# Optimization experiments

Hardware: AMD Instinct MI355X
Metric: run time of the kernel (lower is better)

## Reference

```python
import jax, jax.numpy as jnp
from jax import lax

D_MODEL = 4096
BATCH = 1
SEQ = 16384
DEPTH = 1

MIX_WIDTH = D_MODEL
POOL_WIDTH = D_MODEL // 4
POOL_WINDOWS = (2, 4, 8, 16)
POOL_GROUPS = len(POOL_WINDOWS)
POOL_GROUP_DIM = POOL_WIDTH // POOL_GROUPS
HEAD_DIM = 128
N_HEADS = (MIX_WIDTH - POOL_WIDTH) // HEAD_DIM
N_KV = 4
HPG = N_HEADS // N_KV
KV_WIDTH = N_KV * HEAD_DIM
ROT_DIM = HEAD_DIM // 4
ROPE_THETA = 500000.0
CMP_LEN = 32
CMP_STRIDE = 16
CMP_HIDDEN = 256
SLC_LEN = 64
SLC_TOPK = 16
WIN = 512
Q_BLOCK = 128
D_FF = 11008
CONV_W = 3
PLE_DIM = 256
EPS = 1e-6
NEG = -1e30
BIG = 1e9
OFF_Q = POOL_WIDTH
OFF_KV = OFF_Q + N_HEADS * HEAD_DIM
OFF_G = OFF_KV + 6 * KV_WIDTH
IN_WIDTH = OFF_G + 3 * N_HEADS


def rms_norm(x, w):
    xf = x.astype(jnp.float32)
    y = xf * lax.rsqrt(jnp.mean(xf * xf, axis=-1, keepdims=True) + EPS)
    return (y * w.astype(jnp.float32)).astype(x.dtype)


def rope_partial(x, pos):
    half = ROT_DIM // 2
    inv = ROPE_THETA ** (-jnp.arange(0, ROT_DIM, 2, dtype=jnp.float32) / ROT_DIM)
    ang = pos.astype(jnp.float32)[..., None] * inv
    cos = jnp.cos(ang)[:, :, None, :].astype(x.dtype)
    sin = jnp.sin(ang)[:, :, None, :].astype(x.dtype)
    x1 = x[..., :half]
    x2 = x[..., half:ROT_DIM]
    return jnp.concatenate([x1 * cos - x2 * sin, x2 * cos + x1 * sin, x[..., ROT_DIM:]], axis=-1)


def masked_softmax(s, mask):
    s = jnp.where(mask, s.astype(jnp.float32), NEG)
    return jax.nn.softmax(s, axis=-1) * mask.astype(jnp.float32)


def pool_mixer(u, w_pool, scale):
    B, S, _ = u.shape
    ug = u.reshape(B, S, POOL_GROUPS, POOL_GROUP_DIM).astype(jnp.float32)
    t1 = jnp.arange(1, S + 1, dtype=jnp.float32)
    outs = []
    for gi, w in enumerate(POOL_WINDOWS):
        ch = ug[:, :, gi]
        c = jnp.cumsum(ch, axis=1)
        prev = jnp.pad(c, ((0, 0), (w, 0), (0, 0)))[:, :S]
        cnt = jnp.minimum(t1, float(w))[None, :, None]
        outs.append((c - prev) / cnt - ch)
    m = jnp.stack(outs, axis=2).astype(u.dtype)
    y = jnp.einsum("bsgc,gcd->bsgd", m, w_pool).reshape(B, S, POOL_WIDTH)
    return y * scale


def compress_blocks(kv, pos_emb, w1, w2):
    B, S = kv.shape[:2]
    n_cmp = (S - CMP_LEN) // CMP_STRIDE + 1
    idx = jnp.arange(n_cmp)[:, None] * CMP_STRIDE + jnp.arange(CMP_LEN)[None, :]
    blocks = kv[:, idx] + pos_emb[None, None, :, None, :]
    blocks = blocks.transpose(0, 1, 3, 2, 4).reshape(B, n_cmp, N_KV, CMP_LEN * HEAD_DIM)
    return jax.nn.gelu(blocks @ w1) @ w2


def nsa_attention(q, k_cmp, v_cmp, k_slc, v_slc, k_win, v_win, gates):
    B, S = q.shape[:2]
    n_cmp = k_cmp.shape[1]
    n_slc = S // SLC_LEN
    topk = min(SLC_TOPK, n_slc)
    r = SLC_LEN // CMP_STRIDE
    c = CMP_LEN // CMP_STRIDE
    scale = HEAD_DIM ** -0.5
    cmp_end = jnp.arange(n_cmp) * CMP_STRIDE + CMP_LEN - 1
    kb = k_slc.reshape(B, n_slc, SLC_LEN, N_KV, HEAD_DIM).transpose(0, 3, 1, 2, 4)
    vb = v_slc.reshape(B, n_slc, SLC_LEN, N_KV, HEAD_DIM).transpose(0, 3, 1, 2, 4)
    kw = jnp.pad(k_win, ((0, 0), (WIN, 0), (0, 0), (0, 0)))
    vw = jnp.pad(v_win, ((0, 0), (WIN, 0), (0, 0), (0, 0)))
    bi = jnp.arange(B)[:, None, None, None]
    gi = jnp.arange(N_KV)[None, :, None, None]
    blk_ids = jnp.arange(n_slc)
    pad_imp = r * n_slc + 4 - n_cmp

    def block(qb):
        s0 = qb * Q_BLOCK
        t = s0 + jnp.arange(Q_BLOCK)
        qx = lax.dynamic_slice_in_dim(q, s0, Q_BLOCK, axis=1).reshape(B, Q_BLOCK, N_KV, HPG, HEAD_DIM)
        s_c = jnp.einsum("bqghd,bngd->bghqn", qx, k_cmp) * scale
        p_c = masked_softmax(s_c, cmp_end[None, :] <= t[:, None])
        o_c = jnp.einsum("bghqn,bngd->bqghd", p_c.astype(v_cmp.dtype), v_cmp)
        imp = jnp.pad(p_c.sum(axis=2), ((0, 0), (0, 0), (0, 0), (0, pad_imp)))
        imp_slc = jnp.zeros(imp.shape[:3] + (n_slc,), jnp.float32)
        for m in range(r):
            for n in range(c):
                o = m + n
                imp_slc = imp_slc + imp[..., o:o + r * n_slc:r]
        cur = (t // SLC_LEN)[:, None]
        jj = blk_ids[None, :]
        forced = (jj == 0) | (jj == cur) | (jj == cur - 1)
        sel = jnp.where(jj > cur, NEG, jnp.where(forced, BIG, imp_slc))
        _, idx = lax.top_k(sel, topk)
        ks = kb[bi, gi, idx].reshape(B, N_KV, Q_BLOCK, topk * SLC_LEN, HEAD_DIM)
        vs = vb[bi, gi, idx].reshape(B, N_KV, Q_BLOCK, topk * SLC_LEN, HEAD_DIM)
        kpos = (idx[..., None] * SLC_LEN + jnp.arange(SLC_LEN)).reshape(B, N_KV, 1, Q_BLOCK, topk * SLC_LEN)
        s_s = jnp.einsum("bqghd,bgqkd->bghqk", qx, ks) * scale
        p_s = masked_softmax(s_s, kpos <= t[None, None, None, :, None])
        o_s = jnp.einsum("bghqk,bgqkd->bqghd", p_s.astype(vs.dtype), vs)
        kband = lax.dynamic_slice_in_dim(kw, s0, WIN + Q_BLOCK, axis=1)
        vband = lax.dynamic_slice_in_dim(vw, s0, WIN + Q_BLOCK, axis=1)
        kp = s0 - WIN + jnp.arange(WIN + Q_BLOCK)
        m_w = (kp[None, :] <= t[:, None]) & (kp[None, :] > t[:, None] - WIN) & (kp[None, :] >= 0)
        s_w = jnp.einsum("bqghd,bkgd->bghqk", qx, kband) * scale
        p_w = masked_softmax(s_w, m_w)
        o_w = jnp.einsum("bghqk,bkgd->bqghd", p_w.astype(vband.dtype), vband)
        g = lax.dynamic_slice_in_dim(gates, s0, Q_BLOCK, axis=1)
        shp = (B, Q_BLOCK, N_HEADS, HEAD_DIM)
        out = (g[..., 0:1] * o_c.reshape(shp) + g[..., 1:2] * o_s.reshape(shp)
               + g[..., 2:3] * o_w.reshape(shp))
        return out.reshape(B, Q_BLOCK, N_HEADS * HEAD_DIM)

    out = lax.map(block, jnp.arange(S // Q_BLOCK))
    return out.transpose(1, 0, 2, 3).reshape(B, S, N_HEADS * HEAD_DIM)


def causal_dwconv(a, w, b):
    S = a.shape[1]
    ap = jnp.pad(a, ((0, 0), (CONV_W - 1, 0), (0, 0)))
    y = b
    for k in range(CONV_W):
        y = y + ap[:, k:k + S] * w[k]
    return y


def setup_inputs(seed: int = 0) -> dict:
    key = jax.random.key(seed)
    ks = jax.random.split(key, 32)

    def nrm(k, shape, s):
        return jax.random.normal(k, shape, jnp.float32) * s

    def gain(k, shape):
        return 1.0 + 0.02 * jax.random.normal(k, shape, jnp.float32)

    L = DEPTH
    return {
        "x": nrm(ks[0], (BATCH, SEQ, D_MODEL), 1.0),
        "p": nrm(ks[1], (DEPTH, BATCH, SEQ, PLE_DIM), 1.0),
        "positions": jnp.broadcast_to(jnp.arange(SEQ, dtype=jnp.int32)[None, :], (BATCH, SEQ)),
        "norm1_w": gain(ks[2], (L, D_MODEL)),
        "w_in": nrm(ks[3], (L, D_MODEL, IN_WIDTH), D_MODEL ** -0.5),
        "w_pool": nrm(ks[4], (L, POOL_GROUPS, POOL_GROUP_DIM, POOL_GROUP_DIM), POOL_GROUP_DIM ** -0.5),
        "pool_scale": gain(ks[5], (L, POOL_WIDTH)),
        "q_norm_w": gain(ks[6], (L, HEAD_DIM)),
        "k_norm_cmp_w": gain(ks[7], (L, HEAD_DIM)),
        "k_norm_slc_w": gain(ks[8], (L, HEAD_DIM)),
        "k_norm_win_w": gain(ks[9], (L, HEAD_DIM)),
        "cmp_pos_k": nrm(ks[10], (L, CMP_LEN, HEAD_DIM), 0.02),
        "cmp_pos_v": nrm(ks[11], (L, CMP_LEN, HEAD_DIM), 0.02),
        "cmp_k_w1": nrm(ks[12], (L, CMP_LEN * HEAD_DIM, CMP_HIDDEN), (CMP_LEN * HEAD_DIM) ** -0.5),
        "cmp_k_w2": nrm(ks[13], (L, CMP_HIDDEN, HEAD_DIM), CMP_HIDDEN ** -0.5),
        "cmp_v_w1": nrm(ks[14], (L, CMP_LEN * HEAD_DIM, CMP_HIDDEN), (CMP_LEN * HEAD_DIM) ** -0.5),
        "cmp_v_w2": nrm(ks[15], (L, CMP_HIDDEN, HEAD_DIM), CMP_HIDDEN ** -0.5),
        "w_o": nrm(ks[16], (L, MIX_WIDTH, D_MODEL), MIX_WIDTH ** -0.5),
        "norm2_w": gain(ks[17], (L, D_MODEL)),
        "w_ffn_in": nrm(ks[18], (L, D_MODEL, 2 * D_FF), D_MODEL ** -0.5),
        "conv_w": nrm(ks[19], (L, CONV_W, D_FF), CONV_W ** -0.5),
        "conv_b": nrm(ks[20], (L, D_FF), 0.01),
        "w_ffn_out": nrm(ks[21], (L, D_FF, D_MODEL), D_FF ** -0.5),
        "w_ple_proj": nrm(ks[22], (L, PLE_DIM, D_MODEL), PLE_DIM ** -0.5),
        "ple_norm_w": gain(ks[23], (L, D_MODEL)),
        "ple_gate_norm_w": gain(ks[24], (L, D_MODEL)),
        "w_ple_gate": nrm(ks[25], (L, D_MODEL, D_MODEL), D_MODEL ** -0.5),
    }


def reference(x, p, positions, norm1_w, w_in, w_pool, pool_scale, q_norm_w, k_norm_cmp_w, k_norm_slc_w,
              k_norm_win_w, cmp_pos_k, cmp_pos_v, cmp_k_w1, cmp_k_w2, cmp_v_w1, cmp_v_w2, w_o, norm2_w,
              w_ffn_in, conv_w, conv_b, w_ffn_out, w_ple_proj, ple_norm_w, ple_gate_norm_w, w_ple_gate):
    B, S, _ = x.shape
    n_cmp = (S - CMP_LEN) // CMP_STRIDE + 1
    cmp_end = jnp.arange(n_cmp) * CMP_STRIDE + CMP_LEN - 1
    pos_cmp = positions[:, cmp_end]
    h = x
    for i in range(DEPTH):
        xn = rms_norm(h, norm1_w[i])
        z = xn @ w_in[i]

        def kv(j):
            return z[..., OFF_KV + j * KV_WIDTH:OFF_KV + (j + 1) * KV_WIDTH].reshape(B, S, N_KV, HEAD_DIM)

        u = z[..., :POOL_WIDTH]
        q = z[..., OFF_Q:OFF_KV].reshape(B, S, N_HEADS, HEAD_DIM)
        q = rope_partial(rms_norm(q, q_norm_w[i]), positions)
        kc = compress_blocks(kv(0), cmp_pos_k[i], cmp_k_w1[i], cmp_k_w2[i])
        kc = rope_partial(rms_norm(kc, k_norm_cmp_w[i]), pos_cmp)
        vc = compress_blocks(kv(1), cmp_pos_v[i], cmp_v_w1[i], cmp_v_w2[i])
        k_s = rope_partial(rms_norm(kv(2), k_norm_slc_w[i]), positions)
        v_s = kv(3)
        k_w = rope_partial(rms_norm(kv(4), k_norm_win_w[i]), positions)
        v_w = kv(5)
        gates = jax.nn.sigmoid(z[..., OFF_G:].astype(jnp.float32)).astype(x.dtype).reshape(B, S, N_HEADS, 3)
        o_attn = nsa_attention(q, kc, vc, k_s, v_s, k_w, v_w, gates)
        o_pool = pool_mixer(u, w_pool[i], pool_scale[i])
        h = h + jnp.concatenate([o_pool, o_attn], axis=-1) @ w_o[i]
        hn = rms_norm(h, norm2_w[i])
        ab = hn @ w_ffn_in[i]
        a = causal_dwconv(ab[..., :D_FF], conv_w[i], conv_b[i])
        h = h + (jax.nn.silu(a) * ab[..., D_FF:]) @ w_ffn_out[i]
        e = rms_norm(p[i] @ w_ple_proj[i], ple_norm_w[i])
        g = jax.nn.sigmoid(rms_norm(h, ple_gate_norm_w[i]) @ w_ple_gate[i])
        h = h + e * g
    return h
```

## Files before the change

kernel.hip:

```cpp
#include <hip/hip_runtime.h>
#include <cstdio>
#include <cstdint>

#ifndef PROBE_DBL
#define PROBE_DBL 0
#endif
#define REP(k) _Pragma("unroll") for (int rep_ = 0; rep_ < 1 + ((PROBE_DBL >> (k)) & 1); ++rep_)
#ifndef MK_ONE_LAUNCH
#define MK_ONE_LAUNCH 1
#endif

#define LAS __attribute__((address_space(3)))
typedef unsigned short bf16_t;
typedef short bf16x8 __attribute__((ext_vector_type(8)));
typedef short s16x4 __attribute__((ext_vector_type(4)));
typedef float f32x2 __attribute__((ext_vector_type(2)));
typedef float f32x4 __attribute__((ext_vector_type(4)));
typedef float f32x16 __attribute__((ext_vector_type(16)));
typedef unsigned u32x2 __attribute__((ext_vector_type(2)));
typedef unsigned u32x4 __attribute__((ext_vector_type(4)));
typedef int i32x4 __attribute__((ext_vector_type(4)));
typedef int i32x8 __attribute__((ext_vector_type(8)));

constexpr int S_ = 16384, DM = 4096, INW = 7240, LDZ = 7424, POOLW = 1024, NH = 24, NKV = 4, HPG = 6, HD = 128;
constexpr int OFF_Q = 1024, OFF_KV = 4096, OFF_G = 7168, DFF = 11008, NFI = 22016, PLE = 256, NGATE = 72;
constexpr int ZROWS = S_ + 64, XNROWS = S_ + 256, CHUNK = 8192;
constexpr float EPS = 1e-6f;
constexpr float SM_C = 0.08838834764831845f * 1.4426950408889634f;
constexpr int NWAVES = 8, NTHREADS = 512;
constexpr float WG8_SCALE = 128.0f;

constexpr size_t al256(size_t x) { return (x + 255) / 256 * 256; }
constexpr size_t WS_CTL   = 0;
constexpr size_t CTL_BYTES = 262144;
constexpr size_t WS_CBIAS = WS_CTL + 32768;
constexpr size_t WS_SSQ1 = WS_CTL + 65536, WS_SSQ2 = WS_CTL + 131072, WS_SSQ3 = WS_CTL + 196608;
constexpr size_t WS_WIN   = WS_CTL + CTL_BYTES;
constexpr size_t WS_WO    = WS_WIN + al256((size_t)LDZ * DM * 2);
constexpr size_t WS_WFI   = WS_WO + al256((size_t)DM * DM * 2);
constexpr size_t WS_WFO   = WS_WFI + al256((size_t)NFI * DM * 2);
constexpr size_t WS_WG    = WS_WFO + al256((size_t)DM * DFF * 2);
constexpr size_t WS_WPLE  = WS_WG + al256((size_t)DM * DM * 2);
constexpr size_t WS_WPOOL = WS_WPLE + al256((size_t)DM * PLE * 2);
constexpr size_t WS_WC1K  = WS_WPOOL + al256((size_t)1024 * 256 * 2);
constexpr size_t WS_WC1V  = WS_WC1K + al256((size_t)256 * 4096 * 2);
constexpr size_t WS_COS   = WS_WC1V + al256((size_t)256 * 4096 * 2);
constexpr size_t WS_SIN   = WS_COS + al256((size_t)S_ * 16 * 4);
constexpr size_t WS_TAB   = WS_SIN + al256((size_t)S_ * 16 * 4);
constexpr size_t WS_XNP   = WS_TAB + 4096;
constexpr size_t WS_XN    = WS_XNP + (size_t)2 * DM * 2;
constexpr size_t WS_PB    = WS_XN + al256((size_t)XNROWS * DM * 2);
constexpr size_t WS_XN8   = WS_PB + al256((size_t)S_ * PLE * 2);
constexpr size_t WS_WIN8  = WS_XN8 + al256((size_t)S_ * DM);
constexpr size_t WS_R     = WS_WIN8 + al256((size_t)(OFF_G - POOLW) * DM);
constexpr size_t WS_Z     = WS_R;
constexpr size_t WS_M     = WS_Z + al256((size_t)ZROWS * LDZ * 2);
constexpr size_t WS_G     = WS_M + al256((size_t)S_ * POOLW * 2);
constexpr size_t WS_H1    = WS_G + al256((size_t)S_ * NGATE * 4);
constexpr size_t WS_KC    = WS_H1 + al256((size_t)8192 * 256 * 4);
constexpr size_t WS_VC    = WS_KC + al256((size_t)4 * 1024 * 128 * 2);
constexpr size_t WS_L     = WS_VC + al256((size_t)4 * 1024 * 128 * 2);
constexpr size_t WS_OACC  = WS_L + al256((size_t)S_ * NH * 4);
constexpr size_t WS_IMPP  = WS_OACC + al256((size_t)S_ * 3072 * 4);
constexpr size_t WS_IMPF  = WS_IMPP + al256((size_t)S_ * 4 * 256 * 4);
constexpr size_t WS_BM    = WS_IMPF + al256((size_t)S_ * 4 * 256 * 4);
constexpr size_t WS_MIX   = WS_BM + al256((size_t)S_ * 4 * 8 * 4);
constexpr size_t WS_END_A = WS_MIX + al256((size_t)S_ * DM * 2);
constexpr size_t WS_ERAW  = WS_R;
constexpr size_t WS_ACT   = WS_ERAW + al256((size_t)S_ * DM * 2);
constexpr size_t WS_ERSTD = WS_ACT + al256((size_t)S_ * DFF * 2);
constexpr size_t WS_END_B = WS_ERSTD + al256((size_t)S_ * 4);
static_assert(WS_ERAW + (size_t)S_ * DM * 2 <= WS_Z + (size_t)ZROWS * LDZ * 2, "eraw must fit inside the dead z region while mix is still being read");
constexpr size_t WS_NEED  = WS_END_A > WS_END_B ? WS_END_A : WS_END_B;
static_assert(WS_NEED <= (size_t)1440000000, "workspace map exceeds the guaranteed 4 x largest-tensor bytes");

constexpr int LDS_STAGE = 131072;
constexpr int LDS_MISC  = LDS_STAGE;
constexpr int LDS_XCH   = LDS_STAGE + 64;
constexpr int LDS_BYTES = LDS_XCH + 4096;

__device__ __forceinline__ unsigned cvt_pk_bf16(float lo, float hi) { unsigned r; asm volatile("v_cvt_pk_bf16_f32 %0, %1, %2" : "=v"(r) : "v"(lo), "v"(hi)); return r; }
__device__ __forceinline__ float bf_lo(unsigned u) { return __uint_as_float(u << 16); }
__device__ __forceinline__ float bf_hi(unsigned u) { return __uint_as_float(u & 0xffff0000u); }
__device__ __forceinline__ float bf2f(bf16_t b) { return __uint_as_float(((unsigned)b) << 16); }
__device__ __forceinline__ float wave_sum(float v) {
#pragma unroll
    for (int o = 32; o >= 1; o >>= 1) v += __shfl_xor(v, o);
    return v;
}
__device__ __forceinline__ float wave_max(float v) {
#pragma unroll
    for (int o = 32; o >= 1; o >>= 1) v = fmaxf(v, __shfl_xor(v, o));
    return v;
}
__device__ __forceinline__ float sigmoidf_(float x) { return __builtin_amdgcn_rcpf(1.0f + __expf(-x)); }

#define XB_TMO      128
#define XB_XCNT(j)  (256  + 64 * (j))
#define XB_XSUB(j)  (1280 + 64 * (j))
#define XB_XGEN(j)  (2304 + 64 * (j))
#define XB_TOP      3328
#define XB_TOPGEN   3392
#define XCD_BAR_WORDS 3456
#define XB_SPIN_CAP (1u << 18)
__device__ __forceinline__ unsigned xb_ld(unsigned* p)              { return __hip_atomic_load(p, __ATOMIC_RELAXED, __HIP_MEMORY_SCOPE_AGENT); }
__device__ __forceinline__ unsigned xb_add(unsigned* p, unsigned v) { return __hip_atomic_fetch_add(p, v, __ATOMIC_RELAXED, __HIP_MEMORY_SCOPE_AGENT); }
__device__ __forceinline__ unsigned xb_xcc_id() { return (unsigned)__builtin_amdgcn_s_getreg((3 << 11) | 20) & 0xFu; }
#define XB_SPIN(cond, bar) do { unsigned _sp = 0; while (cond) { __builtin_amdgcn_s_sleep(1); \
    if ((++_sp & 255u) == 0u) { if (xb_ld(&(bar)[XB_TMO])) break; if (_sp > XB_SPIN_CAP) { atomicAdd(&(bar)[XB_TMO], 1u); break; } } } } while (0)
struct XcdBarrier { unsigned* bar; unsigned x; volatile LAS unsigned* st; };
__device__ __forceinline__ XcdBarrier xcd_barrier_post(unsigned* bar, volatile LAS unsigned* st) {
    XcdBarrier b; b.bar = bar; b.x = xb_xcc_id(); b.st = st;
    if (threadIdx.x == 0) (void)xb_add(&bar[XB_XCNT(b.x)], 1u);
    return b;
}
__device__ __forceinline__ void xcd_barrier_complete(unsigned* bar, unsigned x, unsigned& nloc, unsigned& nx) {
    const unsigned G = gridDim.x * gridDim.y * gridDim.z;
    unsigned sum, cnt, mine, sp = 0u;
    for (;;) {
        sum = 0u; cnt = 0u; mine = 0u;
#pragma unroll
        for (unsigned j = 0; j < 16; ++j) { const unsigned c = xb_ld(&bar[XB_XCNT(j)]); sum += c; cnt += (c > 0u) ? 1u : 0u; mine = (j == x) ? c : mine; }
        if (sum == G) break;
        __builtin_amdgcn_s_sleep(1);
        if ((++sp & 255u) == 0u) { if (xb_ld(&bar[XB_TMO])) break; if (sp > XB_SPIN_CAP) { atomicAdd(&bar[XB_TMO], 1u); break; } }
    }
    nloc = mine > 0u ? mine : 1u; nx = cnt > 0u ? cnt : 1u;
}
__device__ __forceinline__ void xcd_barrier(const XcdBarrier& b) {
    asm volatile("s_waitcnt vmcnt(0)" ::: "memory");
    __syncthreads();
    if (threadIdx.x == 0) {
        unsigned* bar = b.bar;
        __builtin_amdgcn_s_waitcnt(0);
        unsigned nloc = b.st[0], nx = b.st[1];
        if (nloc == 0u) { xcd_barrier_complete(bar, b.x, nloc, nx); b.st[0] = nloc; b.st[1] = nx; }
        const unsigned old = xb_add(&bar[XB_XSUB(b.x)], 1u);
        const unsigned gen = old / nloc;
        if (old + 1u == (gen + 1u) * nloc) {
            __builtin_amdgcn_fence(__ATOMIC_RELEASE, "agent");
            asm volatile("s_waitcnt vmcnt(0)" ::: "memory");
            const unsigned og = xb_add(&bar[XB_TOP], 1u);
            const unsigned tg = og / nx;
            if (og + 1u == (tg + 1u) * nx) xb_add(&bar[XB_TOPGEN], 1u);
            else XB_SPIN(xb_ld(&bar[XB_TOPGEN]) == tg, bar);
            __builtin_amdgcn_fence(__ATOMIC_ACQUIRE, "agent");
            xb_add(&bar[XB_XGEN(b.x)], 1u);
            asm volatile("s_waitcnt vmcnt(0)" ::: "memory");
        } else {
            XB_SPIN(xb_ld(&bar[XB_XGEN(b.x)]) == gen, bar);
            __builtin_amdgcn_fence(__ATOMIC_ACQUIRE, "agent");
            asm volatile("s_waitcnt vmcnt(0)" ::: "memory");
        }
    }
    __syncthreads();
}

struct Params {
    const float* x; const float* p; const int* positions; const float* norm1_w; const float* w_in; const float* w_pool; const float* pool_scale;
    const float* q_norm_w; const float* k_norm_cmp_w; const float* k_norm_slc_w; const float* k_norm_win_w; const float* cmp_pos_k; const float* cmp_pos_v;
    const float* cmp_k_w1; const float* cmp_k_w2; const float* cmp_v_w1; const float* cmp_v_w2; const float* w_o; const float* norm2_w; const float* w_ffn_in;
    const float* conv_w; const float* conv_b; const float* w_ffn_out; const float* w_ple_proj; const float* ple_norm_w; const float* ple_gate_norm_w; const float* w_ple_gate;
// ... 514 lines not shown
    unsigned bmw = 0u;
    if (MODE == MODE_SLC) bmw = a.BM[((size_t)tq * 4 + g) * 8];
    asm volatile("s_waitcnt lgkmcnt(0)" ::: "memory");
    __builtin_amdgcn_s_barrier();
    asm volatile("" ::: "memory");
    ISSUE(j0);
    asm volatile("s_waitcnt vmcnt(4) lgkmcnt(0)" : "+v"(bmw), "+v"(negBC), "+v"(qr[0]), "+v"(qr[1]), "+v"(qr[2]), "+v"(qr[3]), "+v"(qr[4]), "+v"(qr[5]), "+v"(qr[6]), "+v"(qr[7]) :: "memory");
    if (j0 + 1 < j1) ISSUE(j0 + 1); if (j0 + 2 < j1) ISSUE(j0 + 2);
    for (int j = j0; j < j1; ++j) {
        const int buf = (j - j0) & 3;
        if (j + 2 < j1) asm volatile("s_waitcnt vmcnt(8)" ::: "memory"); else if (j + 1 < j1) asm volatile("s_waitcnt vmcnt(4)" ::: "memory"); else asm volatile("s_waitcnt vmcnt(0)" ::: "memory");
        __builtin_amdgcn_s_barrier();
        asm volatile("" ::: "memory");
        if (j + 3 < j1) ISSUE(j + 3);
        int lhi = khi;
        if (MODE == MODE_SLC) { if (!((bmw >> (j & 31)) & 1u)) lhi = -1; }
        const int kb = j * KVBLK;
        const bool l_any = (kb + 63 >= klo) && (kb <= lhi);
        const bool l_full = (kb >= klo) && (kb + 63 <= lhi);
        if (__any(l_any)) {
            f32x16 p0, p1;
            qkt(p0, p1, lds + buf * 32768, qr, r32, hi);
            const bool uni = __all(l_full || !l_any);
            const float off = (uni && !l_any) ? -1.0e30f : negBC;
#pragma unroll
            for (int r = 0; r < 16; ++r) p0[r] = __builtin_amdgcn_exp2f(fmaf(p0[r], SM_C, off));
            if (!uni) {
#pragma unroll
                for (int r = 0; r < 16; ++r) { const int k0i = kb + crow(r, hi); p0[r] = (k0i >= klo && k0i <= lhi) ? p0[r] : 0.f; } }
            float ps = 0.f;
#pragma unroll
            for (int r = 0; r < 16; ++r) ps += p0[r];
            bf16x8 pa0, pa1, pa2, pa3; pack_half(p0, pa0, pa1);
            pv_half<0, true>(o, vb0 + buf * 32768, pa0, pa1, p1, off);
            if (!uni) {
#pragma unroll
                for (int r = 0; r < 16; ++r) { const int k1i = kb + 32 + crow(r, hi); p1[r] = (k1i >= klo && k1i <= lhi) ? p1[r] : 0.f; } }
#pragma unroll
            for (int r = 0; r < 16; ++r) ps += p1[r];
            lsum += ps;
            pack_half(p1, pa2, pa3);
            pv_half<2, false>(o, vb0 + buf * 32768, pa2, pa3, p1, off);
        }
        if (MODE == MODE_SLC) { if (((j + 1) & 31) == 0 && j + 1 < j1) { bmw = a.BM[((size_t)tq * 4 + g) * 8 + ((j + 1) >> 5)]; asm volatile("s_waitcnt vmcnt(0)" : "+v"(bmw) :: "memory"); } }
    }
#undef ISSUE
    lsum += __shfl_xor(lsum, 32);
    const float grow = a.G[(size_t)tq * NGATE + hq * 3 + (MODE == MODE_CMP ? 0 : (MODE == MODE_SLC ? 1 : 2))];
    if (hi == 0) { li_l[r32] = lsum; li_l[32 + r32] = rvalid ? grow : 0.f; }
    if (MODE == MODE_CMP) { if (hi == 0) a.L[(size_t)tq * NH + hq] = lsum; }
    asm volatile("s_waitcnt lgkmcnt(0)" ::: "memory");
#pragma unroll
    for (int hf = 0; hf < 2; ++hf) {
        float gtv[8]; float pvv[8][4];
#pragma unroll
        for (int rr = 0; rr < 8; ++rr) { const int r = hf * 8 + rr;
            const int orow = crow(r, hi); const float lv = li_l[orow]; const float rl = lv > 0.f ? __builtin_amdgcn_rcpf(lv) : 0.f;
            const int t = MODE == MODE_SLC ? t0 + wid * 5 + orow / 6 : t0 + wid * 16 + (orow & 15);
            const int h = MODE == MODE_SLC ? g * HPG + orow % 6 : g * HPG + hp * 2 + (orow >> 4);
            const bool valid = !(MODE == MODE_SLC && (orow >= 30 || t >= S_)); const int tc = valid ? t : 0;
            gtv[rr] = li_l[32 + orow] * rl;
            if (MODE != MODE_CMP) { const float* oa = a.OACC + (size_t)tc * 3072 + h * HD + r32;
#pragma unroll
                for (int d0 = 0; d0 < 4; ++d0) pvv[rr][d0] = oa[d0 * 32]; }
        }
#pragma unroll
        for (int rr = 0; rr < 8; ++rr) { const int r = hf * 8 + rr;
            const int orow = crow(r, hi);
            const int t = MODE == MODE_SLC ? t0 + wid * 5 + orow / 6 : t0 + wid * 16 + (orow & 15);
            const int h = MODE == MODE_SLC ? g * HPG + orow % 6 : g * HPG + hp * 2 + (orow >> 4);
            if (MODE == MODE_SLC && (orow >= 30 || t >= S_)) continue;
            float* oa = a.OACC + (size_t)t * 3072 + h * HD + r32;
#pragma unroll
            for (int d0 = 0; d0 < 4; ++d0) {
                const float v = o[d0][r] * gtv[rr];
                if (MODE == MODE_CMP) oa[d0 * 32] = v;
                else if (MODE == MODE_WIN) oa[d0 * 32] = pvv[rr][d0] + v;
                else a.MIX[(size_t)t * DM + POOLW + h * HD + d0 * 32 + r32] = (bf16_t)(cvt_pk_bf16(pvv[rr][d0] + v, 0.f) & 0xffffu);
            }
        }
    }
}

__device__ __forceinline__ void imp_task(const AttnArgs& a, float* IMPP, float* IMPF, int tqi, int g) {
    const int lane = threadIdx.x & 63, fr = lane & 15, fq = lane >> 4;
    const int t = tqi * 16 + fr;
    const int tmax = tqi * 16 + 15;
    if (tmax < 31) return;
    const int lim = t >= 31 ? ((t - 31) >> 4) : -1;
    const int nstep = ((((tmax - 31) >> 4) >> 6) + 1) * 4;
    const float negBC = -a.TAB[512];
    bf16x8 qf[HPG][4]; float rl[HPG];
#pragma unroll
    for (int h = 0; h < HPG; ++h) {
        const bf16_t* qp = a.Z + (size_t)t * LDZ + OFF_Q + (g * HPG + h) * HD + fq * 8;
#pragma unroll
        for (int ks = 0; ks < 4; ++ks) qf[h][ks] = *reinterpret_cast<const bf16x8*>(qp + ks * 32);
        const float lv = a.L[(size_t)t * NH + g * HPG + h]; rl[h] = lv > 0.f ? 1.0f / lv : 0.f;
    }
    const bf16_t* kbase = a.KC + (size_t)g * 1024 * HD + (size_t)fr * HD + fq * 8;
    bf16x8 kf[4], kn[4], kn2[4];
#pragma unroll
    for (int ks = 0; ks < 4; ++ks) { kf[ks] = *reinterpret_cast<const bf16x8*>(kbase + ks * 32); kn[ks] = *reinterpret_cast<const bf16x8*>(kbase + (size_t)(nstep > 1 ? 1 : 0) * 16 * HD + ks * 32); }
    float* op = IMPP + ((size_t)t * 4 + g) * 256 + fq; float* of = IMPF + ((size_t)t * 4 + g) * 256 + fq;
    for (int st = 0; st < nstep; ++st) {
        const int sn = (st + 2 < nstep) ? st + 2 : nstep - 1;
#pragma unroll
        for (int ks = 0; ks < 4; ++ks) kn2[ks] = *reinterpret_cast<const bf16x8*>(kbase + (size_t)sn * 16 * HD + ks * 32);
        f32x4 imp4 = {0.f, 0.f, 0.f, 0.f};
        const int n0 = st * 16 + fq * 4;
#pragma unroll
        for (int h = 0; h < HPG; ++h) {
            f32x4 acc = {0.f, 0.f, 0.f, 0.f};
#pragma unroll
            for (int ks = 0; ks < 4; ++ks) acc = __builtin_amdgcn_mfma_f32_16x16x32_bf16(kf[ks], qf[h][ks], acc, 0, 0, 0);
#pragma unroll
            for (int i = 0; i < 4; ++i) { const float e = __builtin_amdgcn_exp2f(fmaf(acc[i], SM_C, negBC)) * rl[h]; imp4[i] += (n0 + i <= lim) ? e : 0.f; }
        }
        op[st * 4] = imp4[0] + 2.0f * (imp4[1] + imp4[2] + imp4[3]);
        of[st * 4] = imp4[0];
#pragma unroll
        for (int ks = 0; ks < 4; ++ks) { kf[ks] = kn[ks]; kn[ks] = kn2[ks]; }
    }
}

__device__ __forceinline__ void topk_load(const float* IMPP, const float* IMPF, int t, int g, f32x4& pp, f32x4& ff) {
    const int lane = threadIdx.x & 63, cur = t >> 6, jb = lane * 4;
    pp = (f32x4){0.f, 0.f, 0.f, 0.f}; ff = pp;
    if (cur > 15 && jb <= cur) { const size_t base = ((size_t)t * 4 + g) * 256; pp = *(const f32x4*)(IMPP + base + jb); ff = *(const f32x4*)(IMPF + base + jb); }
}
__device__ __forceinline__ void topk_task(const f32x4 pp, const f32x4 ff, unsigned* BM, int t, int g) {
    const int lane = threadIdx.x & 63;
    const int cur = t >> 6;
    unsigned nib = 0u;
    if (cur <= 15) { const int jb = lane * 4;
#pragma unroll
        for (int c = 0; c < 4; ++c) if (jb + c <= cur) nib |= 1u << c; }
    else {
        const int jb = lane * 4;
        unsigned key[4];
        {
            float fnext = __shfl_down(ff[0], 1);
            if (lane == 63) fnext = 0.f;
            const float v0 = pp[0] + ff[1], v1 = pp[1] + ff[2], v2 = pp[2] + ff[3], v3 = pp[3] + fnext;
            key[0] = (jb + 0 >= 1 && jb + 0 <= cur - 2) ? __float_as_uint(fmaxf(v0, 0.f)) + 1u : 0u;
            key[1] = (jb + 1 >= 1 && jb + 1 <= cur - 2) ? __float_as_uint(fmaxf(v1, 0.f)) + 1u : 0u;
            key[2] = (jb + 2 >= 1 && jb + 2 <= cur - 2) ? __float_as_uint(fmaxf(v2, 0.f)) + 1u : 0u;
            key[3] = (jb + 3 >= 1 && jb + 3 <= cur - 2) ? __float_as_uint(fmaxf(v3, 0.f)) + 1u : 0u;
        }
        unsigned prefix = 0u; bool exact = false;
        for (int b = 30; b >= 0; --b) {
            const unsigned trial = prefix | (1u << b);
            const int cnt = __popcll(__ballot(key[0] >= trial)) + __popcll(__ballot(key[1] >= trial)) + __popcll(__ballot(key[2] >= trial)) + __popcll(__ballot(key[3] >= trial));
            if (cnt >= 13) { prefix = trial; if (cnt == 13) { exact = true; break; } }
        }
#pragma unroll
        for (int c = 0; c < 4; ++c) if (exact ? (key[c] >= prefix) : (key[c] > prefix)) nib |= 1u << c;
        if (!exact) {
            int need = 13 - (__popcll(__ballot(key[0] > prefix)) + __popcll(__ballot(key[1] > prefix)) + __popcll(__ballot(key[2] > prefix)) + __popcll(__ballot(key[3] > prefix)));
            unsigned tie = 0u;
#pragma unroll
            for (int c = 0; c < 4; ++c) if (key[c] == prefix) tie |= 1u << c;
            for (int guard = 0; need > 0 && guard < 16; ++guard) {
                const unsigned long long any = __ballot(tie != 0u);
                if (any == 0ull) break;
                const int L = __builtin_ctzll(any);
// ... 282 lines not shown
#ifdef PH_MASK
#define IN(k) (((PH_MASK >> (k)) & 1) && lo <= (k) && (k) < hi)
#else
#define IN(k) (lo <= (k) && (k) < hi)
#endif
#define SEAM(k) do { if (IN(k) && IN((k) + 1)) xcd_barrier(bar); } while (0)
#define PHASE_VARS const Params P = kargs(); const Ptrs W = mkptrs(P.ws); (void)W;
#define ATT_ARGS att::AttnArgs AA{W.Z, W.KC, W.VC, W.G, W.L, W.OACC, W.MIX, W.BM, W.TAB};

    if (IN(0)) { PHASE_VARS REP(0) { phase_prologue(P, W, lds); } SEAM(0); }
    if (IN(1)) {
        PHASE_VARS
        { pg8::GStd g{(const char*)W.XN, (const char*)W.Win, DM, DM, DM / 64}; pg8::StaticOrder S; S.init(S_ / 256, POOLW / 256, G, bid);
          pg8::EpiBf16 E{W.Z, LDZ}; pg8::gemm_phase(lds, g, S, E); }
        { pg8::GStd g{(const char*)(P.ws + WS_XN8), (const char*)(P.ws + WS_WIN8), DM / 2, DM / 2, DM / 128}; pg8::StaticOrder S; S.init(S_ / 256, (OFF_G - POOLW) / 256, G, bid);
          pg8::EpiBf16S E{W.Z + POOLW, LDZ, 1.0f / WG8_SCALE}; pg8::gemm_phase<pg8::GStd, pg8::EpiBf16S, true>(lds, g, S, E); }
        SEAM(1);
    }
    if (IN(2)) {
        PHASE_VARS
        if (G > 64) {
            if (bid < 32) { pg8::GCmp g{(const char*)W.Z, (const char*)W.Wc1k, (const char*)W.Wc1v, 16 * LDZ, 4096, 64}; pg8::StaticOrder S; S.init(32, 1, 32, bid);
                pg8::EpiCmpGelu E{W.H1, (const float*)(P.ws + WS_CBIAS)}; pg8::gemm_phase(lds, g, S, E); }
            else if (bid < 96) {
                pg8::GStd g{(const char*)W.XN, (const char*)(W.Win + (size_t)OFF_G * DM), DM, DM, DM / 64}; pg8::StaticOrder S; S.init(S_ / 256, 1, 64, bid - 32);
                pg8::EpiBf16 E{W.Z + OFF_G, LDZ}; pg8::gemm_phase(lds, g, S, E); }
            else phase_postz(P, W, (bid - 96) * NWAVES + (tid >> 6), (G - 96) * NWAVES);
        } else {
            { pg8::GStd g{(const char*)W.XN, (const char*)(W.Win + (size_t)OFF_G * DM), DM, DM, DM / 64}; pg8::StaticOrder S; S.init(S_ / 256, 1, G, bid);
              pg8::EpiBf16 E{W.Z + OFF_G, LDZ}; pg8::gemm_phase(lds, g, S, E); }
            { pg8::GCmp g{(const char*)W.Z, (const char*)W.Wc1k, (const char*)W.Wc1v, 16 * LDZ, 4096, 64}; pg8::StaticOrder S; S.init(32, 1, G, bid);
              pg8::EpiCmpGelu E{W.H1, (const float*)(P.ws + WS_CBIAS)}; pg8::gemm_phase(lds, g, S, E); }
            phase_postz(P, W, gw, nw);
        }
        SEAM(2);
    }
    if (IN(3)) {
        PHASE_VARS
        {
            const size_t i0 = (size_t)bid * NTHREADS + tid, st = (size_t)G * NTHREADS, NG = (size_t)S_ * NGATE;
            for (size_t ib = i0; ib < NG; ib += 9 * st) { float zv[9];
#pragma unroll
                for (int k = 0; k < 9; ++k) { size_t i = ib + k * st; if (i >= NG) i = NG - 1; const int t = (int)(i / NGATE), c = (int)(i % NGATE); zv[k] = bf2f(W.Z[(size_t)t * LDZ + OFF_G + c]); }
#pragma unroll
                for (int k = 0; k < 9; ++k) { const size_t i = ib + k * st; if (i < NG) W.G[i] = sigmoidf_(zv[k]); } } }
        phase_cmpfin(P, W);
        { pg8::GPool g{(const char*)W.M, (const char*)W.Wpool, POOLW, 256, 4}; pg8::StaticOrder S; S.init(S_ / 256, 4, G, bid);
          pg8::EpiBf16Scale E{W.MIX, DM, P.pool_scale}; pg8::gemm_phase(lds, g, S, E); }
        SEAM(3);
    }
    if (IN(4)) {
        PHASE_VARS ATT_ARGS
        REP(4)
        for (int base = 0, rnd = 0; base < 1536; base += G, ++rnd) {
            int qt, g, hp;
            if (G == 256) { const int x = bid & 7, r = bid >> 3, qp = (rnd / 3) ? 63 - r : r; if (rnd >= 6) break; g = x & 3; qt = 2 * qp + (x >> 2); hp = rnd % 3; }
            else { const int Lu = base + ((rnd & 1) ? G - 1 - bid : bid); if (Lu >= 1536) continue; qt = Lu / 12; const int rem = Lu % 12; g = rem / 3; hp = rem % 3; }
            att::attn_unit<att::MODE_CMP>(AA, (LAS char*)lds, qt, g, hp);
            asm volatile("s_waitcnt vmcnt(0)" ::: "memory");
            att::attn_unit<att::MODE_WIN>(AA, (LAS char*)lds, qt, g, hp);
            if (G == 256 && hp == 2) {
                asm volatile("s_waitcnt vmcnt(0)" ::: "memory");
                const int tqi = qt * 8 + (tid >> 6);
                att::imp_task(AA, W.IMPP, W.IMPF, tqi, g);
                asm volatile("s_waitcnt vmcnt(0)" ::: "memory");
                f32x4 pp, ff, pn, fn; att::topk_load(W.IMPP, W.IMPF, tqi * 16, g, pp, ff);
                for (int q = 0; q < 16; ++q) { att::topk_load(W.IMPP, W.IMPF, tqi * 16 + (q < 15 ? q + 1 : q), g, pn, fn); att::topk_task(pp, ff, W.BM, tqi * 16 + q, g); pp = pn; ff = fn; } } }
        if (G != 256) SEAM(4);
    }
    if (IN(5)) {
        PHASE_VARS ATT_ARGS
        if (G != 256)
        for (int k = gw, r = 0; k < 4096; k += nw, ++r) { const int hiT = (r + 1) * nw < 4096 ? (r + 1) * nw : 4096;
            const int task = (r & 1) ? hiT - 1 - (k - r * nw) : k;
            att::imp_task(AA, W.IMPP, W.IMPF, task >> 2, task & 3);
            asm volatile("s_waitcnt vmcnt(0)" ::: "memory");
            { const int tb = (task >> 2) * 16, gg = task & 3; f32x4 pp, ff, pn, fn;
              att::topk_load(W.IMPP, W.IMPF, tb, gg, pp, ff);
              for (int q = 0; q < 16; ++q) { att::topk_load(W.IMPP, W.IMPF, tb + (q < 15 ? q + 1 : q), gg, pn, fn); att::topk_task(pp, ff, W.BM, tb + q, gg); pp = pn; ff = fn; } } }
        SEAM(5);
    }
    if (IN(6)) {
        PHASE_VARS ATT_ARGS
        REP(6)
        for (int base = 0, rnd = 0; base < 1640 + G; base += G, ++rnd) {
            int ut, g;
            if (G == 256) { const int x = bid & 7, r = bid >> 3, k = rnd * 32 + ((rnd & 1) ? 31 - r : r); if (k >= 205) break; g = x & 3; ut = 409 - (2 * k + (x >> 2)); }
            else { const int Lu = base + ((rnd & 1) ? G - 1 - bid : bid); if (Lu >= 1640) continue; ut = 409 - Lu / 4; g = Lu % 4; }
            att::attn_unit<att::MODE_SLC>(AA, (LAS char*)lds, ut, g, 0); }
        SEAM(6);
    }
    if (IN(7)) {
        PHASE_VARS
        { pg8::GStd g{(const char*)W.MIX, (const char*)W.Wo, DM, DM, DM / 64}; pg8::StaticOrder S; S.init(S_ / 256, DM / 256, G, bid);
          pg8::EpiResNorm E{P.x, P.out, W.XN, P.norm2_w, (float*)(P.ws + WS_SSQ1), DM}; pg8::gemm_phase(lds, g, S, E); }
        { pg8::GStd g{(const char*)W.PB, (const char*)W.Wple, PLE, PLE, PLE / 64}; pg8::StaticOrder S; S.init(S_ / 256, DM / 256, G, bid);
          pg8::EpiBf16Ssq E{W.ERAW, DM, (float*)(P.ws + WS_SSQ3)}; pg8::gemm_phase(lds, g, S, E); }
        SEAM(7);
    }
    if (IN(8)) {
        PHASE_VARS
        pg8::GFfn g{(const char*)W.XN, (const char*)W.Wfi, DM, DM, DM / 64}; pg8::StaticOrder S; S.init(65, DFF / 128, G, bid);
        pg8::EpiFfn E{W.ACT, P.conv_w, P.conv_b, (LAS float*)(lds + LDS_XCH), (const float*)(P.ws + WS_SSQ1)}; REP(8) { pg8::gemm_phase(lds, g, S, E); } SEAM(8);
    }
    if (IN(9)) {
        PHASE_VARS
        pg8::GStd g{(const char*)W.ACT, (const char*)W.Wfo, DFF, DFF, DFF / 64}; pg8::StaticOrder S; S.init(S_ / 256, DM / 256, G, bid);
        pg8::EpiResNormF8 E{P.out, P.out, W.XN, P.ple_gate_norm_w, (float*)(P.ws + WS_SSQ2), DM}; pg8::gemm_phase(lds, g, S, E); SEAM(9);
    }
    if (IN(10)) {
        PHASE_VARS
        pg8::GStd g{(const char*)W.XN, (const char*)W.Wg, DM / 2, DM / 2, DM / 128}; pg8::StaticOrder S; S.init(S_ / 256, DM / 256, G, bid);
        pg8::EpiGate E{P.out, W.ERAW, (const float*)(P.ws + WS_SSQ3), P.ple_norm_w, (const float*)(P.ws + WS_SSQ2), DM, 1.0f / WG8_SCALE};
        pg8::gemm_phase<pg8::GStd, pg8::EpiGate, true>(lds, g, S, E);
    }
#undef IN
#undef SEAM
}

extern "C" void kernel_launch(void* const* d_in, const int* in_sizes, int n_in, void* d_out, int out_size, void* d_ws, size_t ws_size, hipStream_t stream) {
    static int grid = 0;
    if (grid == 0) {
        if (n_in != 27 || in_sizes[0] != S_ * DM || out_size != S_ * DM || ws_size < WS_NEED) {
            fprintf(stderr, "kernel_launch: unexpected shapes (n_in %d, in0 %d, out %d, ws %zu < %zu); nothing launched\n", n_in, n_in > 0 ? in_sizes[0] : -1, out_size, ws_size, (size_t)WS_NEED); grid = -1; return; }
        int dev = 0, cus = 0, per_cu = 0;
        if (hipGetDevice(&dev) != hipSuccess || hipDeviceGetAttribute(&cus, hipDeviceAttributeMultiprocessorCount, dev) != hipSuccess) { grid = -1; return; }
        if (hipFuncSetAttribute((const void*)fwd, hipFuncAttributeMaxDynamicSharedMemorySize, LDS_BYTES) != hipSuccess) { fprintf(stderr, "kernel_launch: hipFuncSetAttribute failed\n"); grid = -1; return; }
        if (hipOccupancyMaxActiveBlocksPerMultiprocessor(&per_cu, (const void*)fwd, NTHREADS, LDS_BYTES) != hipSuccess || per_cu < 1) { fprintf(stderr, "kernel_launch: occupancy query says %d\n", per_cu); (void)hipGetLastError(); }
        grid = cus > 256 ? 256 : cus;
    }
    if (grid < 0) return;
    (void)hipMemsetAsync((char*)d_ws + WS_CTL, 0, CTL_BYTES, stream);
    Params P{};
    const float** fp = (const float**)&P;
    P.x = (const float*)d_in[0]; P.p = (const float*)d_in[1]; P.positions = (const int*)d_in[2]; P.norm1_w = (const float*)d_in[3]; P.w_in = (const float*)d_in[4];
    P.w_pool = (const float*)d_in[5]; P.pool_scale = (const float*)d_in[6]; P.q_norm_w = (const float*)d_in[7]; P.k_norm_cmp_w = (const float*)d_in[8];
    P.k_norm_slc_w = (const float*)d_in[9]; P.k_norm_win_w = (const float*)d_in[10]; P.cmp_pos_k = (const float*)d_in[11]; P.cmp_pos_v = (const float*)d_in[12];
    P.cmp_k_w1 = (const float*)d_in[13]; P.cmp_k_w2 = (const float*)d_in[14]; P.cmp_v_w1 = (const float*)d_in[15]; P.cmp_v_w2 = (const float*)d_in[16];
    P.w_o = (const float*)d_in[17]; P.norm2_w = (const float*)d_in[18]; P.w_ffn_in = (const float*)d_in[19]; P.conv_w = (const float*)d_in[20]; P.conv_b = (const float*)d_in[21];
    P.w_ffn_out = (const float*)d_in[22]; P.w_ple_proj = (const float*)d_in[23]; P.ple_norm_w = (const float*)d_in[24]; P.ple_gate_norm_w = (const float*)d_in[25]; P.w_ple_gate = (const float*)d_in[26];
    (void)fp;
    P.out = (float*)d_out; P.ws = (unsigned char*)d_ws;
#if MK_ONE_LAUNCH
    P.ph_lo = 0; P.ph_hi = N_PHASES;
    hipLaunchKernelGGL(fwd, dim3(grid), dim3(NTHREADS), LDS_BYTES, stream, P);
#else
    for (int ph = 0; ph < N_PHASES; ++ph) { P.ph_lo = ph; P.ph_hi = ph + 1; hipLaunchKernelGGL(fwd, dim3(grid), dim3(NTHREADS), LDS_BYTES, stream, P); }
#endif
    const hipError_t le = hipPeekAtLastError();
    if (le != hipSuccess) fprintf(stderr, "kernel_launch: launch failed: %s\n", hipGetErrorName(le));
}
```

Baseline: 7.251 ms.

## Add dedicated 16-row MFMA selected-block attention kernel with 4-deep LDS ring

Replaces the generic selected-branch attention unit with a specialised slc16_unit. Each wave handles 6 tokens × 6 heads packed into 16-row MFMA tiles, with 48 tokens per unit instead of 40. K/V blocks are streamed through a 4-buffer LDS ring via global_load_lds, and V is read with transposed LDS loads. The goal is to cut wasted MFMA rows and hide global latency during the gathered top-k block attention. In exchange it moves the LDS misc/barrier layout, adds substantial new code, and raises register pressure.

```diff
diff --git a/kernel.hip b/kernel.hip
--- a/kernel.hip
+++ b/kernel.hip
@@ -6,6 +6,9 @@
 #define PROBE_DBL 0
 #endif
 #define REP(k) _Pragma("unroll") for (int rep_ = 0; rep_ < 1 + ((PROBE_DBL >> (k)) & 1); ++rep_)
+#ifndef SLC16
+#define SLC16 1
+#endif
 #ifndef MK_ONE_LAUNCH
 #define MK_ONE_LAUNCH 1
 #endif
@@ -75,9 +78,9 @@
 static_assert(WS_NEED <= (size_t)1440000000, "workspace map exceeds the guaranteed 4 x largest-tensor bytes");
 
 constexpr int LDS_STAGE = 131072;
-constexpr int LDS_MISC  = LDS_STAGE;
 constexpr int LDS_XCH   = LDS_STAGE + 64;
-constexpr int LDS_BYTES = LDS_XCH + 4096;
+constexpr int LDS_MISC  = 147456;
+constexpr int LDS_BYTES = LDS_MISC + 64;
 
 __device__ __forceinline__ unsigned cvt_pk_bf16(float lo, float hi) { unsigned r; asm volatile("v_cvt_pk_bf16_f32 %0, %1, %2" : "=v"(r) : "v"(lo), "v"(hi)); return r; }
 __device__ __forceinline__ float bf_lo(unsigned u) { return __uint_as_float(u << 16); }
@@ -758,6 +761,168 @@
     }
 }
 
+constexpr int SLC_KIMG = 64 * 272, SLC_BUF = SLC_KIMG + 64 * 288, LDS_SLCX = 4 * SLC_BUF;
+static_assert(LDS_SLCX + 3072 <= LDS_MISC, "slc ring overlaps the barrier words");
+__device__ __forceinline__ bf16x8 lds_b128(int adr) { return *reinterpret_cast<const LAS bf16x8*>((LAS char*)(unsigned long)(unsigned)adr); }
+__device__ __forceinline__ void slc16_unit(const AttnArgs& a, LAS char* ldsL, int ut, int g) {
+    char* lds = (char*)ldsL;
+    const int tid = threadIdx.x, wid = __builtin_amdgcn_readfirstlane(tid >> 6), lane = tid & 63, fr = lane & 15, fq = lane >> 4;
+    float* li_l = (float*)(lds + LDS_SLCX) + wid * 96;
+    const int t0 = ut * 48, tlast = (t0 + 47) < S_ ? (t0 + 47) : S_ - 1, j0 = 0, j1 = (tlast >> 6) + 1;
+    const bf16_t* Kb = a.Z + OFF_KV + 2 * 512 + g * HD; const long ldk = LDZ;
+    int tqb[3]; bool rv[3];
+#pragma unroll
+    for (int b = 0; b < 3; ++b) { const int tr = t0 + wid * 6 + 2 * b + fr / 6; rv[b] = fr < 12 && tr < S_; tqb[b] = tr < S_ ? tr : S_ - 1; }
+    const int hq = g * HPG + fr % 6;
+    float negBC = -a.TAB[513];
+    bf16x8 qf[3][4];
+#pragma unroll
+    for (int b = 0; b < 3; ++b) { const bf16_t* qp = a.Z + (size_t)tqb[b] * LDZ + OFF_Q + hq * HD + fq * 8;
+#pragma unroll
+        for (int ks = 0; ks < 4; ++ks) qf[b][ks] = *reinterpret_cast<const bf16x8*>(qp + ks * 32); }
+    f32x4 o[3][8]; float lsum[3];
+#pragma unroll
+    for (int b = 0; b < 3; ++b) { lsum[b] = 0.f;
+#pragma unroll
+        for (int c = 0; c < 8; ++c) o[b][c] = (f32x4){0.f, 0.f, 0.f, 0.f}; }
+    const int q4 = fr >> 2, p4 = fr & 3, lbase = (int)(uintptr_t)ldsL;
+    const int kaddr0 = lbase + fr * 272 + fq * 16;
+    const int vaddr0 = lbase + SLC_KIMG + (4 * fq + q4) * 288 + (p4 >> 1) * 16 + (p4 & 1) * 8;
+    unsigned so[5]; int ldst[5];
+#pragma unroll
+    for (int i = 0; i < 5; ++i) { int Pc = wid + 8 * i; if (Pc >= 35) Pc -= 35; const bool isv = Pc >= 17; const int p = (isv ? Pc - 17 : Pc) * 64 + lane;
+        int row, ch; if (isv) { row = p / 18; ch = p % 18; } else { row = p / 17; ch = p % 17; } if (ch >= 16) ch = 0;
+        so[i] = (unsigned)(row * ldk + ch * 8) * 2u + (isv ? 1024u : 0u);
+        ldst[i] = __builtin_amdgcn_readfirstlane(isv ? SLC_KIMG + (Pc - 17) * 1024 : Pc * 1024); }
+#define ISSUE16(jt) do { const int _b = ((jt) - j0) & 3; const char* _kp = (const char*)Kb + (size_t)(jt) * KVBLK * ldk * 2; \
+    _Pragma("unroll") for (int _i = 0; _i < 5; ++_i) { asm volatile("" : "+v"(so[_i])); \
+        __builtin_amdgcn_global_load_lds((const unsigned*)(_kp + so[_i]), (LAS unsigned*)(ldsL + _b * SLC_BUF + ldst[_i]), 16, 0, 0); } } while (0)
+    unsigned bmw[3];
+#pragma unroll
+    for (int b = 0; b < 3; ++b) bmw[b] = a.BM[((size_t)tqb[b] * 4 + g) * 8];
+    asm volatile("s_waitcnt lgkmcnt(0)" ::: "memory");
+    __builtin_amdgcn_s_barrier();
+    asm volatile("" ::: "memory");
+    ISSUE16(j0);
+    asm volatile("s_waitcnt vmcnt(5) lgkmcnt(0)" : "+v"(bmw[0]), "+v"(bmw[1]), "+v"(bmw[2]), "+v"(negBC), "+v"(qf[0][0]), "+v"(qf[0][1]), "+v"(qf[0][2]), "+v"(qf[0][3]),
+                 "+v"(qf[1][0]), "+v"(qf[1][1]), "+v"(qf[1][2]), "+v"(qf[1][3]), "+v"(qf[2][0]), "+v"(qf[2][1]), "+v"(qf[2][2]), "+v"(qf[2][3]) :: "memory");
+    if (j0 + 1 < j1) ISSUE16(j0 + 1); if (j0 + 2 < j1) ISSUE16(j0 + 2);
+    int kadr = kaddr0, vadr = vaddr0;
+    for (int j = j0; j < j1; ++j) {
+        const int buf = (j - j0) & 3;
+        if (j + 2 < j1) asm volatile("s_waitcnt vmcnt(10)" ::: "memory"); else if (j + 1 < j1) asm volatile("s_waitcnt vmcnt(5)" ::: "memory"); else asm volatile("s_waitcnt vmcnt(0)" ::: "memory");
+        __builtin_amdgcn_s_barrier();
+        asm volatile("" ::: "memory");
+        if (j + 3 < j1) ISSUE16(j + 3);
+        const int kb = j * KVBLK;
+#define KF16(ks, mt) lds_b128(kadr + 64 * (ks) + 4352 * (mt))
+#define TRA(dst, off) asm volatile("ds_read_b64_tr_b16 %0, %1 offset:%2" : "=v"(dst) : "v"(vadr), "n"(off))
+#define VLOAD(dst, s, h) _Pragma("unroll") for (int _c = 0; _c < 4; ++_c) { TRA(dst[_c][0], 32 * (4 * (h) + _c) + 9216 * (s)); TRA(dst[_c][1], 32 * (4 * (h) + _c) + 9216 * (s) + 4608); }
+#define VWAIT(n, d) asm volatile("s_waitcnt lgkmcnt(" #n ")" : "+v"(d[0][0]), "+v"(d[0][1]), "+v"(d[1][0]), "+v"(d[1][1]), "+v"(d[2][0]), "+v"(d[2][1]), "+v"(d[3][0]), "+v"(d[3][1]))
+#define PVMMA(src, pa, h) _Pragma("unroll") for (int _c = 0; _c < 4; ++_c) o[b][4 * (h) + _c] = __builtin_amdgcn_mfma_f32_16x16x32_bf16(pa, \
+            (bf16x8){src[_c][0][0], src[_c][0][1], src[_c][0][2], src[_c][0][3], src[_c][1][0], src[_c][1][1], src[_c][1][2], src[_c][1][3]}, o[b][4 * (h) + _c], 0, 0, 0);
+#define EXPH(h, pw) { if (uni) { _Pragma("unroll") for (int mt = 2 * (h); mt < 2 * (h) + 2; ++mt) _Pragma("unroll") for (int i = 0; i < 4; ++i) { \
+                            const float e_ = __builtin_amdgcn_exp2f(fmaf(acc[mt][i], SM_C, off)); acc[mt][i] = e_; ps += e_; } } \
+                      else { asm volatile("" ::: "memory"); _Pragma("unroll") for (int mt = 2 * (h); mt < 2 * (h) + 2; ++mt) _Pragma("unroll") for (int i = 0; i < 4; ++i) { \
+                            float e_ = __builtin_amdgcn_exp2f(fmaf(acc[mt][i], SM_C, off)); e_ = (16 * mt + i <= lim4) ? e_ : 0.f; acc[mt][i] = e_; ps += e_; } } \
+                      pw.x = cvt_pk_bf16(acc[2 * (h)][0], acc[2 * (h)][1]); pw.y = cvt_pk_bf16(acc[2 * (h)][2], acc[2 * (h)][3]); \
+                      pw.z = cvt_pk_bf16(acc[2 * (h) + 1][0], acc[2 * (h) + 1][1]); pw.w = cvt_pk_bf16(acc[2 * (h) + 1][2], acc[2 * (h) + 1][3]); }
+#pragma unroll
+        for (int b = 0; b < 3; ++b) {
+            const bool sel = rv[b] && ((bmw[b] >> (j & 31)) & 1u);
+            const int lim = tqb[b] - kb;
+            const bool l_any = sel && lim >= 0, l_full = sel && lim >= 63;
+            if (__any(l_any)) {
+                f32x4 acc[4]; bf16x8 ka[4], kc[4]; s16x4 va[4][2], vc[4][2];
+#pragma unroll
+                for (int mt = 0; mt < 4; ++mt) ka[mt] = KF16(0, mt);
+#pragma unroll
+                for (int mt = 0; mt < 4; ++mt) kc[mt] = KF16(1, mt);
+                __builtin_amdgcn_sched_barrier(0);
+#pragma unroll
+                for (int mt = 0; mt < 4; ++mt) acc[mt] = __builtin_amdgcn_mfma_f32_16x16x32_bf16(ka[mt], qf[b][0], (f32x4){0.f, 0.f, 0.f, 0.f}, 0, 0, 0);
+#pragma unroll
+                for (int mt = 0; mt < 4; ++mt) ka[mt] = KF16(2, mt);
+                __builtin_amdgcn_sched_barrier(0);
+#pragma unroll
+                for (int mt = 0; mt < 4; ++mt) acc[mt] = __builtin_amdgcn_mfma_f32_16x16x32_bf16(kc[mt], qf[b][1], acc[mt], 0, 0, 0);
+#pragma unroll
+                for (int mt = 0; mt < 4; ++mt) kc[mt] = KF16(3, mt);
+                __builtin_amdgcn_sched_barrier(0);
+#pragma unroll
+                for (int mt = 0; mt < 4; ++mt) acc[mt] = __builtin_amdgcn_mfma_f32_16x16x32_bf16(ka[mt], qf[b][2], acc[mt], 0, 0, 0);
+                __builtin_amdgcn_sched_barrier(0);
+#pragma unroll
+                for (int mt = 0; mt < 4; ++mt) acc[mt] = __builtin_amdgcn_mfma_f32_16x16x32_bf16(kc[mt], qf[b][3], acc[mt], 0, 0, 0);
+                __builtin_amdgcn_sched_barrier(0);
+                VLOAD(va, 0, 0)
+                VLOAD(vc, 0, 1)
+                const bool uni = __all(l_full || !l_any);
+                const float off = (uni && !l_any) ? -1.0e30f : negBC;
+                const int lim4 = l_any ? lim - 4 * fq : -1;
+                float ps = 0.f;
+                u32x4 pw0, pw1;
+                EXPH(0, pw0)
+                const bf16x8 pa0 = *reinterpret_cast<bf16x8*>(&pw0);
+                __builtin_amdgcn_sched_barrier(0);
+                VWAIT(8, va);
+                PVMMA(va, pa0, 0)
+                __builtin_amdgcn_sched_barrier(0);
+                VLOAD(va, 1, 0)
+                VWAIT(8, vc);
+                PVMMA(vc, pa0, 1)
+                __builtin_amdgcn_sched_barrier(0);
+                VLOAD(vc, 1, 1)
+                EXPH(1, pw1)
+                const bf16x8 pa1 = *reinterpret_cast<bf16x8*>(&pw1);
+                lsum[b] += ps;
+                __builtin_amdgcn_sched_barrier(0);
+                VWAIT(8, va);
+                PVMMA(va, pa1, 0)
+                __builtin_amdgcn_sched_barrier(0);
+                VWAIT(0, vc);
+                PVMMA(vc, pa1, 1)
+                __builtin_amdgcn_sched_barrier(0);
+            }
+        }
+#undef TRA
+#undef VWAIT
+#undef EXPH
+#undef KF16
+#undef VLOAD
+#undef PVMMA
+        if (((j + 1) & 31) == 0 && j + 1 < j1) {
+#pragma unroll
+            for (int b = 0; b < 3; ++b) bmw[b] = a.BM[((size_t)tqb[b] * 4 + g) * 8 + ((j + 1) >> 5)];
+            asm volatile("s_waitcnt vmcnt(0)" : "+v"(bmw[0]), "+v"(bmw[1]), "+v"(bmw[2]) :: "memory"); }
+        { const int step = buf == 3 ? -3 * SLC_BUF : SLC_BUF; kadr += step; vadr += step; asm volatile("" : "+v"(kadr), "+v"(vadr)); }
+    }
+#undef ISSUE16
+    float grow[3];
+#pragma unroll
+    for (int b = 0; b < 3; ++b) grow[b] = a.G[(size_t)tqb[b] * NGATE + hq * 3 + 1];
+#pragma unroll
+    for (int b = 0; b < 3; ++b) { float ls = lsum[b]; ls += __shfl_xor(ls, 16); ls += __shfl_xor(ls, 32);
+        if (fq == 0) { li_l[b * 32 + fr] = ls; li_l[b * 32 + 16 + fr] = rv[b] ? grow[b] : 0.f; } }
+    asm volatile("s_waitcnt lgkmcnt(0)" ::: "memory");
+#pragma unroll
+    for (int b = 0; b < 3; ++b) {
+        float pv_[4][8]; float gtv[4];
+#pragma unroll
+        for (int i = 0; i < 4; ++i) { const int q = 4 * fq + i; const float lv = li_l[b * 32 + q]; gtv[i] = li_l[b * 32 + 16 + q] * (lv > 0.f ? __builtin_amdgcn_rcpf(lv) : 0.f);
+            const int t = t0 + wid * 6 + 2 * b + q / 6, h = g * HPG + q % 6; const bool valid = q < 12 && t < S_; const int tc = valid ? t : 0;
+            const float* oa = a.OACC + (size_t)tc * 3072 + h * HD + fr;
+#pragma unroll
+            for (int c = 0; c < 8; ++c) pv_[i][c] = oa[c * 16]; }
+#pragma unroll
+        for (int i = 0; i < 4; ++i) { const int q = 4 * fq + i; const int t = t0 + wid * 6 + 2 * b + q / 6, h = g * HPG + q % 6;
+            if (q >= 12 || t >= S_) continue;
+            bf16_t* mp = a.MIX + (size_t)t * DM + POOLW + h * HD + fr;
+#pragma unroll
+            for (int c = 0; c < 8; ++c) mp[c * 16] = (bf16_t)(cvt_pk_bf16(pv_[i][c] + o[b][c][i] * gtv[i], 0.f) & 0xffffu); }
+    }
+}
+
 __device__ __forceinline__ void imp_task(const AttnArgs& a, float* IMPP, float* IMPF, int tqi, int g) {
     const int lane = threadIdx.x & 63, fr = lane & 15, fq = lane >> 4;
     const int t = tqi * 16 + fr;
@@ -1206,12 +1371,20 @@
     }
     if (IN(6)) {
         PHASE_VARS ATT_ARGS
+#if SLC16
+        for (int base = 0, rnd = 0; base < 1368 + G; base += G, ++rnd) {
+            int ut, g;
+            if (G == 256) { const int x = bid & 7, r = bid >> 3, k = rnd * 32 + ((rnd & 1) ? 31 - r : r); if (k >= 171) break; g = x & 3; ut = 341 - (2 * k + (x >> 2)); }
+            else { const int Lu = base + ((rnd & 1) ? G - 1 - bid : bid); if (Lu >= 1368) continue; ut = 341 - Lu / 4; g = Lu % 4; }
+            att::slc16_unit(AA, (LAS char*)lds, ut, g); }
+#else
         REP(6)
         for (int base = 0, rnd = 0; base < 1640 + G; base += G, ++rnd) {
             int ut, g;
             if (G == 256) { const int x = bid & 7, r = bid >> 3, k = rnd * 32 + ((rnd & 1) ? 31 - r : r); if (k >= 205) break; g = x & 3; ut = 409 - (2 * k + (x >> 2)); }
             else { const int Lu = base + ((rnd & 1) ? G - 1 - bid : bid); if (Lu >= 1640) continue; ut = 409 - Lu / 4; g = Lu % 4; }
             att::attn_unit<att::MODE_SLC>(AA, (LAS char*)lds, ut, g, 0); }
+#endif
         SEAM(6);
     }
     if (IN(7)) {
```

New measurement: 7.150 ms. About the same (-1.4%).
